# Performance work log

Hardware: AMD Instinct MI355X
Metric: run time of the kernel (lower is better)

The kernel has to match this reference:

```python
import math
import jax
import jax.numpy as jnp
from jax import lax
import numpy as np

D_MODEL = 1024
BATCH = 2
SEQ = 16384
DEPTH = 2

ML_HEADS = 4
ML_DIM = 64
ML_WIDTH = ML_HEADS * ML_DIM
ML_CHUNK = 64
CONV_W = 4
DA_HEADS = 4
DA_QK_DIM = 32
DA_V_DIM = 2 * DA_QK_DIM
DA_WIDTH = DA_HEADS * DA_V_DIM
NSA_HEADS = 8
NSA_GROUPS = 2
NSA_REP = NSA_HEADS // NSA_GROUPS
NSA_DIM = 64
NSA_WIDTH = NSA_HEADS * NSA_DIM
NSA_KV = NSA_GROUPS * NSA_DIM
CMP_BLOCK = 32
CMP_STRIDE = 16
CMP_HIDDEN = 4 * NSA_DIM
SEL_BLOCK = 64
SEL_TOPK = 16
WINDOW = 512
Q_BLOCK = 128
D_MIX = ML_WIDTH + DA_WIDTH + NSA_WIDTH
D_FF = 4 * D_MODEL
EPS = 1e-6
FORCE_SCORE = 1e4
IN_SIZES = (ML_WIDTH, ML_WIDTH, ML_WIDTH, ML_WIDTH, ML_HEADS, ML_HEADS,
            2 * DA_HEADS * DA_QK_DIM, 2 * DA_HEADS * DA_QK_DIM, DA_WIDTH,
            NSA_WIDTH, NSA_KV, NSA_KV, NSA_KV, NSA_KV, NSA_KV, NSA_KV, 3 * NSA_HEADS)
IN_COLS = sum(IN_SIZES)


F32 = jnp.float32


def rmsnorm(x, g):
    xf = x.astype(F32)
    y = xf * lax.rsqrt(jnp.mean(xf * xf, axis=-1, keepdims=True) + EPS)
    return (y * g).astype(x.dtype)


def head_rmsnorm(x, g, heads):
    B, S, W = x.shape
    xf = x.astype(F32).reshape(B, S, heads, W // heads)
    y = xf * lax.rsqrt(jnp.mean(xf * xf, axis=-1, keepdims=True) + EPS)
    return y.reshape(B, S, W) * g


def masked_softmax(s, mask):
    s = jnp.where(mask, s.astype(F32), -jnp.inf)
    m = jnp.max(s, axis=-1, keepdims=True)
    m = jnp.where(jnp.isfinite(m), m, 0.0)
    p = jnp.exp(s - m)
    den = jnp.sum(p, axis=-1, keepdims=True)
    return p / jnp.where(den > 0, den, 1.0)


def causal_dwconv(x, w):
    return lax.conv_general_dilated(
        x, w[:, None, :].astype(x.dtype), window_strides=(1,), padding=[(CONV_W - 1, 0)],
        dimension_numbers=('NWC', 'WIO', 'NWC'), feature_group_count=x.shape[-1])


def mlstm(q, k, v, i_pre, f_pre):
    B, S, H, d = q.shape
    L = ML_CHUNK
    NC = S // L

    def chunk(t):
        return t.astype(F32).reshape(B, NC, L, H, -1).transpose(0, 3, 1, 2, 4)

    q = chunk(q)
    k = chunk(k) * (d ** -0.5)
    v = chunk(v)
    ig = i_pre.astype(F32).reshape(B, NC, L, H).transpose(0, 3, 1, 2)
    logf = jax.nn.log_sigmoid(f_pre.astype(F32)).reshape(B, NC, L, H).transpose(0, 3, 1, 2)
    b = jnp.cumsum(logf, axis=-1)
    g = b[..., -1]
    a = g[..., None] - b + ig
    a_max = jnp.max(a, axis=-1)
    w = jnp.exp(a - a_max[..., None])
    c_loc = jnp.einsum('bhcl,bhclv,bhclk->bhcvk', w, v, k)
    n_loc = jnp.einsum('bhcl,bhclk->bhck', w, k)

    def step(carry, xs):
        C, n, m = carry
        gc, amc, Cl, nl = xs
        m_new = jnp.maximum(gc + m, amc)
        s_prev = jnp.exp(gc + m - m_new)
        s_loc = jnp.exp(amc - m_new)
        C_new = s_prev[..., None, None] * C + s_loc[..., None, None] * Cl
        n_new = s_prev[..., None] * n + s_loc[..., None] * nl
        return (C_new, n_new, m_new), (C, n, m)

    init = (jnp.zeros((B, H, d, d), F32), jnp.zeros((B, H, d), F32), jnp.zeros((B, H), F32))
    xs = (jnp.moveaxis(g, 2, 0), jnp.moveaxis(a_max, 2, 0),
          jnp.moveaxis(c_loc, 2, 0), jnp.moveaxis(n_loc, 2, 0))
    _, (C_prev, n_prev, m_prev) = lax.scan(step, init, xs)
    C_prev = jnp.moveaxis(C_prev, 0, 2)
    n_prev = jnp.moveaxis(n_prev, 0, 2)
    m_prev = jnp.moveaxis(m_prev, 0, 2)

    causal = jnp.tril(jnp.ones((L, L), dtype=bool))
    D = jnp.where(causal, b[..., :, None] - b[..., None, :] + ig[..., None, :], -jnp.inf)
    inter_log = b + m_prev[..., None]
    m_t = jnp.maximum(inter_log, jnp.max(D, axis=-1))
    wts = jnp.exp(D - m_t[..., None]) * jnp.einsum('bhctd,bhcsd->bhcts', q, k)
    s_inter = jnp.exp(inter_log - m_t)
    num = (jnp.einsum('bhcts,bhcsv->bhctv', wts, v)
           + s_inter[..., None] * jnp.einsum('bhcvk,bhctk->bhctv', C_prev, q))
    den = jnp.sum(wts, axis=-1) + s_inter * jnp.einsum('bhck,bhctk->bhct', n_prev, q)
    h = num / jnp.maximum(jnp.abs(den), jnp.exp(-m_t))[..., None]
    return h.transpose(0, 2, 3, 1, 4).reshape(B, S, H * d)


def diff_attention(q, k, v, lam, lam_init, gain):
    B, S, _ = q.shape
    H, d = DA_HEADS, DA_QK_DIM
    q = q.reshape(B, S, H, 2, d).transpose(0, 2, 3, 1, 4) * (d ** -0.5)
    k = k.reshape(B, S, H, 2, d).transpose(0, 2, 3, 1, 4)
    v = v.reshape(B, S, H, DA_V_DIM).transpose(0, 2, 1, 3)
    kpos = jnp.arange(S)

    def block(qb):
        q0 = qb * Q_BLOCK
        qblk = lax.dynamic_slice_in_dim(q, q0, Q_BLOCK, axis=3)
        s = jnp.einsum('bhmqd,bhmkd->bhmqk', qblk, k, preferred_element_type=F32)
        qpos = q0 + jnp.arange(Q_BLOCK)
        s = jnp.where(kpos[None, :] <= qpos[:, None], s, -jnp.inf)
        p = jax.nn.softmax(s, axis=-1)
        att = p[:, :, 0] - lam * p[:, :, 1]
        return jnp.einsum('bhqk,bhkv->bhqv', att, v.astype(F32))

    o = lax.map(block, jnp.arange(S // Q_BLOCK))
    o = o.transpose(1, 0, 3, 2, 4).reshape(B, S, DA_WIDTH)
    return head_rmsnorm(o, gain, DA_HEADS) * (1.0 - lam_init)


def nsa_attention(q, kc_raw, vc_raw, ks_raw, vs_raw, kw_raw, vw_raw, gate_pre, pe, w1, w2):
    B, S, _ = q.shape
    G, R, d = NSA_GROUPS, NSA_REP, NSA_DIM
    q = q.reshape(B, S, G, R, d).transpose(0, 2, 3, 1, 4) * (d ** -0.5)
    gates = jax.nn.sigmoid(gate_pre.reshape(B, S, G, R, 3).transpose(0, 2, 3, 1, 4))

    def to_g(t):
        return t.reshape(B, S, G, d).transpose(0, 2, 1, 3)

    ncb = (S - CMP_BLOCK) // CMP_STRIDE + 1
    tok = (jnp.arange(ncb) * CMP_STRIDE)[:, None] + jnp.arange(CMP_BLOCK)[None, :]

    def compress(t, pe_, w1_, w2_):
        blk = to_g(t)[:, :, tok] + pe_
        hid = jax.nn.gelu(blk.reshape(B, G, ncb, CMP_BLOCK * d) @ w1_)
        return hid @ w2_

    k_cmp = compress(kc_raw, pe[0], w1[0], w2[0])
    v_cmp = compress(vc_raw, pe[1], w1[1], w2[1])
    cmp_end = jnp.arange(ncb) * CMP_STRIDE + CMP_BLOCK - 1

    nsb = S // SEL_BLOCK
    n_sel = min(SEL_TOPK, nsb)
    k_sel = to_g(ks_raw).reshape(B, G, nsb, SEL_BLOCK, d)
    v_sel = to_g(vs_raw).reshape(B, G, nsb, SEL_BLOCK, d)
    ratio = SEL_BLOCK // CMP_STRIDE
    lead = CMP_BLOCK // CMP_STRIDE - 1
    blk_ids = jnp.arange(nsb)
    bi = jnp.arange(B)[:, None, None, None]
    gi = jnp.arange(G)[None, :, None, None]

    pad = ((0, 0), (0, 0), (WINDOW, 0), (0, 0))
    k_win = jnp.pad(to_g(kw_raw), pad)
    v_win = jnp.pad(to_g(vw_raw), pad)

    def block(qb):
        q0 = qb * Q_BLOCK
        qblk = lax.dynamic_slice_in_dim(q, q0, Q_BLOCK, axis=3)
        gblk = lax.dynamic_slice_in_dim(gates, q0, Q_BLOCK, axis=3)
        qpos = q0 + jnp.arange(Q_BLOCK)

        s = jnp.einsum('bgrqd,bgcd->bgrqc', qblk, k_cmp, preferred_element_type=F32)
        p_cmp = masked_softmax(s, cmp_end[None, :] <= qpos[:, None])
        o_cmp = jnp.einsum('bgrqc,bgcd->bgrqd', p_cmp, v_cmp.astype(F32))

        imp = jnp.pad(jnp.sum(p_cmp, axis=2), ((0, 0), (0, 0), (0, 0), (lead, ratio + lead)))
        p_slc = jnp.zeros((B, G, Q_BLOCK, nsb), F32)
        for o in range(-lead, ratio):
            st = lead + o
            p_slc = p_slc + imp[..., st:st + ratio * nsb:ratio]
        cur = qpos // SEL_BLOCK
        forced = ((blk_ids[None, :] == 0) | (blk_ids[None, :] == cur[:, None])
                  | (blk_ids[None, :] == cur[:, None] - 1))
        causal_blk = blk_ids[None, :] * SEL_BLOCK <= qpos[:, None]
        score = jnp.where(forced, FORCE_SCORE, jnp.where(causal_blk, p_slc, -1.0))
        _, idx = lax.top_k(score, n_sel)
        ksb = k_sel[bi, gi, idx]
        vsb = v_sel[bi, gi, idx]
        pos = idx[..., None] * SEL_BLOCK + jnp.arange(SEL_BLOCK)
        smask = (pos <= qpos[:, None, None]).reshape(B, G, 1, Q_BLOCK, n_sel * SEL_BLOCK)
        s = jnp.einsum('bgrqd,bgqnld->bgrqnl', qblk, ksb, preferred_element_type=F32)
        p = masked_softmax(s.reshape(B, G, R, Q_BLOCK, n_sel * SEL_BLOCK), smask)
        o_sel = jnp.einsum('bgrqm,bgqmd->bgrqd', p,
                           vsb.reshape(B, G, Q_BLOCK, n_sel * SEL_BLOCK, d).astype(F32))

        kwb = lax.dynamic_slice_in_dim(k_win, q0, Q_BLOCK + WINDOW, axis=2)
        vwb = lax.dynamic_slice_in_dim(v_win, q0, Q_BLOCK + WINDOW, axis=2)
        wpos = q0 - WINDOW + jnp.arange(Q_BLOCK + WINDOW)
        rel = qpos[:, None] - wpos[None, :]
        wmask = (rel >= 0) & (rel < WINDOW) & (wpos[None, :] >= 0)
        s = jnp.einsum('bgrqd,bgkd->bgrqk', qblk, kwb, preferred_element_type=F32)
        o_win = jnp.einsum('bgrqk,bgkd->bgrqd', masked_softmax(s, wmask), vwb.astype(F32))

        gf = gblk.astype(F32)
        return gf[..., 0:1] * o_cmp + gf[..., 1:2] * o_sel + gf[..., 2:3] * o_win

    o = lax.map(block, jnp.arange(S // Q_BLOCK))
    return o.transpose(1, 0, 4, 2, 3, 5).reshape(B, S, NSA_WIDTH)


def token_mixer(h, layer_idx, w_in, ml_conv, ml_gate_bias, ml_norm, da_lambda, da_norm,
                nsa_pe, nsa_w1, nsa_w2, w_out):
    B, S, _ = h.shape
    z = h @ w_in
    splits = [int(c) for c in np.cumsum(IN_SIZES)[:-1]]
    (ml_q, ml_k, ml_v, ml_o, ml_i, ml_f, da_q, da_k, da_v,
     ns_q, ns_kc, ns_vc, ns_ks, ns_vs, ns_kw, ns_vw, ns_g) = jnp.split(z, splits, axis=-1)

    qk = jax.nn.silu(causal_dwconv(jnp.concatenate([ml_q, ml_k], axis=-1), ml_conv))
    ml_q, ml_k = jnp.split(qk, 2, axis=-1)
    i_pre = ml_i + ml_gate_bias[:ML_HEADS]
    f_pre = ml_f + ml_gate_bias[ML_HEADS:]
    hd = (B, S, ML_HEADS, ML_DIM)
    y_ml = mlstm(ml_q.reshape(hd), ml_k.reshape(hd), ml_v.reshape(hd), i_pre, f_pre)
    y_ml = head_rmsnorm(jax.nn.sigmoid(ml_o.astype(F32)) * y_ml, ml_norm, ML_HEADS)

    lam_init = 0.8 - 0.6 * math.exp(-0.3 * layer_idx)
    lf = da_lambda.astype(F32)
    lam = jnp.exp(jnp.sum(lf[0] * lf[1])) - jnp.exp(jnp.sum(lf[2] * lf[3])) + lam_init
    y_da = diff_attention(da_q, da_k, da_v, lam, lam_init, da_norm)

# ... rest of the reference not shown
```

## Files before the change

### kernel.hip

```cpp
#include <hip/hip_runtime.h>
#include <hip/hip_cooperative_groups.h>
#include <cstdio>
#include <cstdint>
namespace cg = cooperative_groups;
namespace pg8 {
#define PG8_LAS __attribute__((address_space(3)))
typedef unsigned short bf16_t;
typedef short bf16x8 __attribute__((ext_vector_type(8)));
typedef float f32x4 __attribute__((ext_vector_type(4)));
typedef unsigned u32x4 __attribute__((ext_vector_type(4)));
constexpr int BM = 256, BK = 64, HALF = 128, HTB = HALF * BK * 2  , STAGE_BYTES = 8 * HTB, NXCD = 8, WGM = 8;

__host__ __device__ __forceinline__ int lds_byte(int r, int c) { const int st = (r >> 4) * 2 + (c >> 5), rr = r & 15, cc = c & 31, ob = rr * 64 + cc * 2; return st * 1024 + (ob ^ (((ob >> 9) & 1) << 5)); }
__host__ __device__ __forceinline__ void stage_rc(int b, int& R, int& C) { const int st = b / 1024, sb = b % 1024, swz = sb ^ (((sb >> 9) & 1) << 5); R = (st >> 1) * 16 + swz / 64; C = (st & 1) * 32 + (swz % 64) / 2; }
__host__ __device__ __forceinline__ int perm32(int rho) { const int n = rho >> 4, i = rho & 15; return 8 * (i >> 2) + 4 * n + (i & 3); }

struct Unit { int pm, pn; };
struct Gemm { const bf16_t* A; const bf16_t* Bt; int M, N, K; };

struct StaticOrder {
    int nM, nN, nwg, G, c;
    __host__ __device__ void init(int M, int N, int G_, int c_) { nM = M / BM; nN = N / BM; nwg = nM * nN; G = G_; c = c_; }
    __host__ __device__ bool next(int i, Unit& u) const {
        const long L = (long)i * G + c; if (L >= nwg) return false;
// ... 624 lines not shown
    const float c = 0.125f * LOG2E;
    TL_DECL
    for (int item = p.bid; item < 1024; item += p.gdim) {
        const int bg = item >> 8, qb = item & 255, b = bg >> 1, g = bg & 1, head = g * 4 + hh;
        const bf16_t* Kg = Z + (size_t)b * SEQ * ZLD + C_KW + g * 64;
        const bf16_t* Vg = Z + (size_t)b * SEQ * ZLD + C_VW + g * 64;
        const int q0w = qb * 64 + 32 * qs, qpos = q0w + r; const size_t row = (size_t)b * SEQ + qpos;
        bf16x8 qf[4];
#pragma unroll
        for (int ks = 0; ks < 4; ++ks) qf[ks] = scale_frag(*(const bf16x8*)(Z + row * ZLD + C_NSQ + head * 64 + 16 * ks + 8 * h), c);
        float m = NEG, l = 0.f; f32x16 o0, o1;
#pragma unroll
        for (int i = 0; i < 16; ++i) { o0[i] = 0.f; o1[i] = 0.f; }
        const int tlo = qb >= 8 ? qb - 8 : 0;
        TL_BEGIN(Kg, ZLD, Vg, ZLD, tlo, qb + 1);
        for (int t = tlo, bi = 0; t <= qb; ++t, bi ^= 1) {
            const LAS bf16_t* Ks = Ks0 + bi * TLB; const LAS bf16_t* Vt = Ks + 64 * KP;
#pragma unroll
            for (int sub = 0; sub < 2; ++sub) {
                const int k0 = 64 * t + 32 * sub;
                if (k0 > q0w + 31 || k0 + 31 <= q0w - 512) continue;
                const bool nm = !((k0 + 31 <= q0w) && (k0 > q0w + 31 - 512));
                attn_sub<4, 1>(m, l, o0, o1, qf, Ks, Vt, 32 * sub, 0, k0, qpos, 1.0f, nm, r, h);
            }
            TL_NEXT(Kg, ZLD, Vg, ZLD, t, qb + 1, bi);
        }
        l += __shfl_xor(l, 32);
        const float gate = sigmoidf_(G[row * 32 + 8 + head * 3 + 2]);
        const float sc = (m > -1e29f) ? gate / l : 0.f;
        bf16_t* arow = ACCW + row * 512 + head * 64;
#pragma unroll
        for (int g4 = 0; g4 < 4; ++g4) { const int dv = 8 * g4 + 4 * h;
            u32x2 a, bq; a.x = pk2(o0[4 * g4] * sc, o0[4 * g4 + 1] * sc); a.y = pk2(o0[4 * g4 + 2] * sc, o0[4 * g4 + 3] * sc);
            bq.x = pk2(o1[4 * g4] * sc, o1[4 * g4 + 1] * sc); bq.y = pk2(o1[4 * g4 + 2] * sc, o1[4 * g4 + 3] * sc);
            *(u32x2*)(arow + dv) = a; *(u32x2*)(arow + 32 + dv) = bq; }
    }
}

__device__ __forceinline__ float gelu_tanh(float x) { const float u = 0.7978845608028654f * (x + 0.044715f * x * x * x); const float e = __expf(2.f * u); const float th = 1.f - 2.f / (e + 1.f); return 0.5f * x * (1.f + th); }
__device__ __forceinline__ void phase_compress(const Params& p, int layer, LAS unsigned char* lds, const bf16_t* Z, bf16_t* KC, int tid, int wid, int lane) {
    LAS bf16_t* As = (LAS bf16_t*)lds;
    LAS bf16_t* Hs = As + 32 * 72;
    const int r = lane & 31, h = lane >> 5;
    const float* CB = (const float*)(p.ws + WS_CB);
    for (int item = p.bid; item < 256; item += p.gdim) {
        const int kv = item >> 7, bg = (item >> 5) & 3, rt = item & 31, c0 = rt * 32, b = bg >> 1, g = bg & 1;
        const bf16_t* src = Z + (size_t)b * SEQ * ZLD + (kv ? C_VC : C_KC) + g * 64;
        const bf16_t* W1 = (const bf16_t*)(p.ws + WS_WC1) + (size_t)(layer * 2 + kv) * 256 * 2048;
        const bf16_t* W2 = (const bf16_t*)(p.ws + WS_WC2) + (size_t)(layer * 2 + kv) * 64 * 256;
        const int n = wid * 32 + r;
        f32x16 acc;
#pragma unroll
        for (int i = 0; i < 16; ++i) acc[i] = 0.f;
        bf16x8 bf[4]; u32x4 av = {0u, 0u, 0u, 0u};
#define CMPRS_LOAD(tok_) do { _Pragma("unroll") for (int ks_ = 0; ks_ < 4; ++ks_) bf[ks_] = *(const bf16x8*)(W1 + (size_t)n * 2048 + (tok_) * 64 + 16 * ks_ + 8 * h); \
            if (tid < 256) { int token_ = 16 * (c0 + (tid >> 3)) + (tok_); token_ = token_ < SEQ ? token_ : SEQ - 1; av = *(const u32x4*)(src + (size_t)token_ * ZLD + (tid & 7) * 8); } } while (0)
        CMPRS_LOAD(0);
        for (int tok = 0; tok < 32; ++tok) {
            __syncthreads();
            if (tid < 256) *(LAS u32x4*)(As + (tid >> 3) * 72 + (tid & 7) * 8) = av;
            bf16x8 bc[4];
#pragma unroll
            for (int ks = 0; ks < 4; ++ks) bc[ks] = bf[ks];
            __syncthreads();
            if (tok + 1 < 32) CMPRS_LOAD(tok + 1);
#pragma unroll
            for (int ks = 0; ks < 4; ++ks) { const bf16x8 a = *(const LAS bf16x8*)(As + r * 72 + 16 * ks + 8 * h); acc = __builtin_amdgcn_mfma_f32_32x32x16_bf16(a, bc[ks], acc, 0, 0, 0); }
        }
#undef CMPRS_LOAD
        const float bias = CB[(layer * 2 + kv) * 256 + n];
#pragma unroll
        for (int i = 0; i < 16; ++i) Hs[rowi32(i, h) * 264 + n] = f2bf(gelu_tanh(acc[i] + bias));
        __syncthreads();
        if (wid < 2) {
            f32x16 o;
#pragma unroll
            for (int i = 0; i < 16; ++i) o[i] = 0.f;
            const int n2 = wid * 32 + r;
#pragma unroll
            for (int ks = 0; ks < 16; ++ks) { const bf16x8 a = *(const LAS bf16x8*)(Hs + r * 264 + 16 * ks + 8 * h); const bf16x8 bw = *(const bf16x8*)(W2 + (size_t)n2 * 256 + 16 * ks + 8 * h);
                o = __builtin_amdgcn_mfma_f32_32x32x16_bf16(a, bw, o, 0, 0, 0); }
#pragma unroll
            for (int i = 0; i < 16; ++i) { float v = o[i];
#if DBG_SCRUBKC
                if (!(fabsf(v) < 1e4f)) v = 0.f;
#endif
                KC[((size_t)(kv * 4 + bg) * 1024 + c0 + rowi32(i, h)) * 64 + n2] = f2bf(v); }
        }
        __syncthreads();
    }
}

typedef unsigned long long u64_t;
__device__ __forceinline__ unsigned pk4_fp8(float a, float b, float c, float d) { int w = __builtin_amdgcn_cvt_pk_fp8_f32(a, b, 0, false); w = __builtin_amdgcn_cvt_pk_fp8_f32(c, d, w, true); return (unsigned)w; }
__device__ __forceinline__ u32x2 bf8_to_fp8(u32x4 v) {
    u32x2 o;
    o.x = pk4_fp8(__uint_as_float(v.x << 16), __uint_as_float(v.x & 0xffff0000u), __uint_as_float(v.y << 16), __uint_as_float(v.y & 0xffff0000u));
    o.y = pk4_fp8(__uint_as_float(v.z << 16), __uint_as_float(v.z & 0xffff0000u), __uint_as_float(v.w << 16), __uint_as_float(v.w & 0xffff0000u));
    return o;
}
__device__ __forceinline__ void phase_vst(const Params& p, LAS unsigned char* lds, const bf16_t* Z, unsigned char* K8, unsigned char* V8T, int tid) {
    LAS bf16_t* Vt = (LAS bf16_t*)lds;
    const int vkey = tid & 63, vch = tid >> 6;
    for (int item = p.bid; item < 1024; item += p.gdim) {
        const int bg = item >> 8, tt = item & 255, b = bg >> 1, g = bg & 1;
        const u32x4 v = *(const u32x4*)(Z + ((size_t)b * SEQ + 64 * tt + vkey) * ZLD + C_VS + g * 64 + vch * 8);
        { const int key = tid >> 3, ch = tid & 7;
          const u32x4 kk = *(const u32x4*)(Z + ((size_t)b * SEQ + 64 * tt + key) * ZLD + C_KS + g * 64 + ch * 8);
          *(u32x2*)(K8 + ((size_t)bg * SEQ + 64 * tt + key) * 64 + (ch & 3) * 16 + (ch >> 2) * 8) = bf8_to_fp8(kk); }
        __syncthreads();
        Vt[(vch * 8 + 0) * VP + vkey] = (bf16_t)(v.x & 0xffffu); Vt[(vch * 8 + 1) * VP + vkey] = (bf16_t)(v.x >> 16);
        Vt[(vch * 8 + 2) * VP + vkey] = (bf16_t)(v.y & 0xffffu); Vt[(vch * 8 + 3) * VP + vkey] = (bf16_t)(v.y >> 16);
        Vt[(vch * 8 + 4) * VP + vkey] = (bf16_t)(v.z & 0xffffu); Vt[(vch * 8 + 5) * VP + vkey] = (bf16_t)(v.z >> 16);
        Vt[(vch * 8 + 6) * VP + vkey] = (bf16_t)(v.w & 0xffffu); Vt[(vch * 8 + 7) * VP + vkey] = (bf16_t)(v.w >> 16);
        __syncthreads();
        const int dv = tid >> 3, ch = tid & 7;
        *(u32x2*)(V8T + (((size_t)bg * 256 + tt) * 64 + dv) * 64 + (ch & 3) * 16 + (ch >> 2) * 8) = bf8_to_fp8(*(const LAS u32x4*)(Vt + dv * VP + ch * 8));
    }
}

__device__ __forceinline__ void ml_scan_line(float* __restrict__ pc, size_t stride, const float* __restrict__ GA, float* __restrict__ MP, int bh, bool write_m);
__device__ __forceinline__ void phase_cmp(const Params& p, LAS unsigned char* lds, const bf16_t* Z, const float* G, const bf16_t* KC, const bf16_t* ACCW, float* ACC, int* IDX,
// ... 157 lines not shown
    mt = fmaxf(mt, __shfl_xor(mt, 16)); mt = fmaxf(mt, __shfl_xor(mt, 32));
    const float mn = fmaxf(m, mt);
    float alpha = 1.f;
    if (__any(mn != m)) {
        alpha = ex2((m - mn) * c);
#pragma unroll
        for (int d = 0; d < 4; ++d) o[d] = o[d] * alpha;
    }
    m = mn;
    f32x2_t ps2 = {0.f, 0.f}; const f32x2_t c2 = {c, c}, mn2 = {mn, mn}, e8 = {8.f, 8.f};
#pragma unroll
    for (int ht = 0; ht < 8; ++ht)
#pragma unroll
        for (int e = 0; e < 4; e += 2) { f32x2_t tt = {s[ht][e], s[ht][e + 1]}; tt = (tt - mn2) * c2 + e8; s[ht][e] = ex2(tt.x); s[ht][e + 1] = ex2(tt.y); const f32x2_t pp = {s[ht][e], s[ht][e + 1]}; ps2 += pp; }
    l = l * alpha + (ps2.x + ps2.y);
#pragma unroll
    for (int half = 0; half < 2; ++half) {
        const long pa = mk64(pk4_fp8(s[2 * half][0], s[2 * half][1], s[2 * half][2], s[2 * half][3]), pk4_fp8(s[2 * half + 1][0], s[2 * half + 1][1], s[2 * half + 1][2], s[2 * half + 1][3]));
        const long pbb = mk64(pk4_fp8(s[4 + 2 * half][0], s[4 + 2 * half][1], s[4 + 2 * half][2], s[4 + 2 * half][3]), pk4_fp8(s[4 + 2 * half + 1][0], s[4 + 2 * half + 1][1], s[4 + 2 * half + 1][2], s[4 + 2 * half + 1][3]));
#pragma unroll
        for (int d = 0; d < 4; ++d) {
            o[d] = __builtin_amdgcn_mfma_f32_16x16x32_fp8_fp8(half ? A.v[d].y : A.v[d].x, pa, o[d], 0, 0, 0);
            o[d] = __builtin_amdgcn_mfma_f32_16x16x32_fp8_fp8(half ? B.v[d].y : B.v[d].x, pbb, o[d], 0, 0, 0); }
    }
}
__device__ __forceinline__ void phase_sel(const Params& p, LAS unsigned char* lds, const bf16_t* Z, const float* G, const unsigned char* K8, const unsigned char* V8T, const float* ACC, const int* IDX, bf16_t* Mixed, int tid, int wid, int lane) {
    const int cc = lane & 15, q4 = lane >> 4, hh = cc & 3;
    const float c = 0.125f * LOG2E;
    const int gw = p.bid * 8 + wid, NGW = p.gdim * 8;
    int idx_n = -1, bg_staged = -1;
#define SEL_PREFETCH(pi) do { const int bg_ = (pi) >> 14, t_ = (pi) & (SEQ - 1), b_ = bg_ >> 1, g_ = bg_ & 1, cur_ = t_ >> 6; const size_t row_ = (size_t)b_ * SEQ + t_; \
        idx_n = (lane < 16) ? IDX[(row_ * 2 + g_) * 16 + lane] : -1; \
        } while (0)
    if (gw < 4 * SEQ) SEL_PREFETCH(gw);
    for (int pidx = gw; pidx < 4 * SEQ; pidx += NGW) {
        const int bg = pidx >> 14, t = pidx & (SEQ - 1), b = bg >> 1, g = bg & 1, cur = t >> 6;
        const size_t row = (size_t)b * SEQ + t;
        const int myidx = idx_n;
        const u32x4 qr0 = *(const u32x4*)(Z + row * ZLD + C_NSQ + (g * 4 + hh) * 64 + 8 * q4), qr1 = *(const u32x4*)(Z + row * ZLD + C_NSQ + (g * 4 + hh) * 64 + 32 + 8 * q4);
        u32x4 st[2];
#pragma unroll
        for (int i = 0; i < 2; ++i) { const int isv = tid >> 8, off = (tid & 255) * 16; const int fb = i == 0 ? (cur > 0 ? cur - 1 : 0) : cur;
            st[i] = *(const u32x4*)((isv ? V8T : K8) + (size_t)bg * SEQ * 64 + (size_t)fb * 4096 + off); }
        __syncthreads();
#pragma unroll
        for (int i = 0; i < 2; ++i) { const int isv = tid >> 8, off = (tid & 255) * 16; *(LAS u32x4*)(lds + (1 + i) * 8192 + isv * 4096 + off) = st[i]; }
        if (bg != bg_staged) { const int isv = tid >> 8, off = (tid & 255) * 16;
            *(LAS u32x4*)(lds + isv * 4096 + off) = *(const u32x4*)((isv ? V8T : K8) + (size_t)bg * SEQ * 64 + off); bg_staged = bg; }
        __syncthreads();
        if (pidx + NGW < 4 * SEQ) SEL_PREFETCH(pidx + NGW);
        long qf[2];
        { const u32x2 qa = bf8_to_fp8(qr0), qb2 = bf8_to_fp8(qr1); qf[0] = mk64(qa.x, qa.y); qf[1] = mk64(qb2.x, qb2.y); }
        const int nblk = __builtin_popcountll(__ballot(myidx >= 0));
        float m = NEG, l = 0.f; f32x4 o[4];
#pragma unroll
        for (int d = 0; d < 4; ++d) o[d] = (f32x4){0.f, 0.f, 0.f, 0.f};
        const unsigned char* Kb = K8 + (size_t)bg * SEQ * 64;
        const unsigned char* Vb = V8T + (size_t)bg * SEQ * 64;
        SelBuf b0, b1, b2, b3;
        const int last = nblk - 1;
#define SEL_IDX(i) __shfl(myidx, (i) < last ? (i) : last)
        int j0 = SEL_IDX(0), j1 = SEL_IDX(1), j2 = SEL_IDX(2), j3 = SEL_IDX(3);
        sel_load_any(b0, Kb, Vb, lds, j0, cur, cc, q4); sel_load_any(b1, Kb, Vb, lds, j1, cur, cc, q4); sel_load_any(b2, Kb, Vb, lds, j2, cur, cc, q4); sel_load_any(b3, Kb, Vb, lds, j3, cur, cc, q4);
        for (int k = 0; k < nblk; k += 4) {
            sel_compute2(m, l, o, qf, b0, b1, j0 * 64, j1 * 64, j0 == cur, j1 == cur, k + 1 < nblk, t, c, q4);
            if (k + 4 < nblk) { j0 = SEL_IDX(k + 4); j1 = SEL_IDX(k + 5); sel_load_any(b0, Kb, Vb, lds, j0, cur, cc, q4); sel_load_any(b1, Kb, Vb, lds, j1, cur, cc, q4); }
            if (k + 2 < nblk) sel_compute2(m, l, o, qf, b2, b3, j2 * 64, j3 * 64, j2 == cur, j3 == cur, k + 3 < nblk, t, c, q4);
            if (k + 6 < nblk) { j2 = SEL_IDX(k + 6); j3 = SEL_IDX(k + 7); sel_load_any(b2, Kb, Vb, lds, j2, cur, cc, q4); sel_load_any(b3, Kb, Vb, lds, j3, cur, cc, q4); }
        }
#undef SEL_IDX
        l += __shfl_xor(l, 16); l += __shfl_xor(l, 32);
        if (cc < 4) {
            const int head = g * 4 + cc;
            const float sc = (m > -1e29f) ? sigmoidf_(G[row * 32 + 8 + head * 3 + 1]) / l : 0.f;
#pragma unroll
            for (int d = 0; d < 4; ++d) { const int dv = 16 * d + 4 * q4; const f32x4 a = *(const f32x4*)(ACC + row * 512 + head * 64 + dv);
                u32x2 w; w.x = pk2(a.x + o[d][0] * sc, a.y + o[d][1] * sc); w.y = pk2(a.z + o[d][2] * sc, a.w + o[d][3] * sc);
                *(u32x2*)(Mixed + row * DM + 512 + head * 64 + dv) = w; }
        }
    }
#undef SEL_PREFETCH
}

__device__ __forceinline__ float ml_conv_silu(const bf16_t* Z, const float* conv, int b, int t, int zcol, int ch) {
    float a = 0.f;
#pragma unroll
    for (int j = 0; j < 4; ++j) { const int tt = t - 3 + j; if (tt >= 0) a += conv[j * 512 + ch] * bf2f(Z[((size_t)b * SEQ + tt) * ZLD + zcol]); }
    return a * sigmoidf_(a);
}
__device__ __forceinline__ void conv8_silu(const u32x4 (&zr)[4], const float* conv, int ch0, float scale, float (&o)[8]) {
    float acc[8];
#pragma unroll
    for (int i = 0; i < 8; ++i) acc[i] = 0.f;
#pragma unroll
    for (int j = 0; j < 4; ++j) { float z[8]; unpack8(zr[j], z); const f32x4 w0 = *(const f32x4*)(conv + j * 512 + ch0), w1 = *(const f32x4*)(conv + j * 512 + ch0 + 4);
#pragma unroll
        for (int i = 0; i < 4; ++i) { acc[i] += w0[i] * z[i]; acc[4 + i] += w1[i] * z[4 + i]; } }
#pragma unroll
    for (int i = 0; i < 8; ++i) o[i] = acc[i] * sigmoidf_(acc[i]) * scale;
}
__device__ __forceinline__ void load_taps(const bf16_t* Z, int b, int t, int zcol0, u32x4 (&zr)[4]) {
#pragma unroll
    for (int j = 0; j < 4; ++j) { const int tt = t - 3 + j; zr[j] = (tt >= 0) ? *(const u32x4*)(Z + ((size_t)b * SEQ + tt) * ZLD + zcol0) : (u32x4){0u, 0u, 0u, 0u}; }
}
constexpr int MLP = 72;
__device__ __forceinline__ void phase_ml_local(const Params& p, int layer, LAS unsigned char* lds, const bf16_t* Z, const float* G, float* CL, float* NL, float* GA, int tid, int wid, int lane) {
    LAS bf16_t* KsT = (LAS bf16_t*)lds;
    LAS bf16_t* VtW = KsT + 64 * MLP;
    LAS float* wl = (LAS float*)(VtW + 64 * MLP);
    const float* conv = p.ml_conv + layer * 4 * 512; const float* bias = p.ml_gate_bias + layer * 8;
    const int li = tid >> 3, d0 = (tid & 7) * 8, r = lane & 31, h = lane >> 5;
    u32x4 zk[4], zv = {0u, 0u, 0u, 0u};
#define MLL_LOAD(it_) do { const int bh_ = (it_) >> 8, b_ = bh_ >> 2, hd_ = bh_ & 3, t_ = ((it_) & 255) * 64 + li; load_taps(Z, b_, t_, C_MLK + hd_ * 64 + d0, zk); \
        zv = *(const u32x4*)(Z + ((size_t)b_ * SEQ + t_) * ZLD + C_MLV + hd_ * 64 + d0); } while (0)
    if (p.bid < 2048) MLL_LOAD(p.bid);
    for (int item = p.bid; item < 2048; item += p.gdim) {
        const int bh = item >> 8, ck = item & 255, b = bh >> 2, hd = bh & 3, t0 = ck * 64;
        __syncthreads();
        if (wid == 0) {
            const size_t row = (size_t)b * SEQ + t0 + lane;
            const float ig = G[row * 32 + hd] + bias[hd], lf = log_sigmoid(G[row * 32 + 4 + hd] + bias[4 + hd]);
            const float bs = wave_incl_scan(lf, lane), gsum = __shfl(bs, 63), a = gsum - bs + ig, amax = wave_max(a);
            wl[lane] = __expf(a - amax);
            if (lane == 0) { GA[(bh * 256 + ck) * 2] = gsum; GA[(bh * 256 + ck) * 2 + 1] = amax; }
        }
        __syncthreads();
        { float k8[8], v8[8]; conv8_silu(zk, conv, 256 + hd * 64 + d0, 0.125f, k8); unpack8(zv, v8); const float w = wl[li];
#pragma unroll
          for (int i = 0; i < 8; ++i) { KsT[(d0 + i) * MLP + li] = f2bf(k8[i]); VtW[(d0 + i) * MLP + li] = f2bf(v8[i] * w); } }
        __syncthreads();
        if (item + p.gdim < 2048) MLL_LOAD(item + p.gdim);
        if (wid < 4) {
            const int vi = wid >> 1, ki = wid & 1;
            f32x16 acc;
#pragma unroll
            for (int i = 0; i < 16; ++i) acc[i] = 0.f;
#pragma unroll
            for (int ks = 0; ks < 4; ++ks) { const bf16x8 av = *(const LAS bf16x8*)(VtW + (32 * vi + r) * MLP + 16 * ks + 8 * h), bk = *(const LAS bf16x8*)(KsT + (32 * ki + r) * MLP + 16 * ks + 8 * h);
                acc = __builtin_amdgcn_mfma_f32_32x32x16_bf16(av, bk, acc, 0, 0, 0); }
            float* dst = CL + (size_t)(bh * 256 + ck) * 4096 + 32 * ki + r;
#pragma unroll
            for (int i = 0; i < 16; ++i) dst[(32 * vi + rowi32(i, h)) * 64] = acc[i];
        } else if (wid == 4) {
            float n = 0.f;
            for (int l8 = 0; l8 < 64; l8 += 8) { float kk[8]; unpack8(*(const LAS u32x4*)(KsT + lane * MLP + l8), kk);
#pragma unroll
                for (int i = 0; i < 8; ++i) n += wl[l8 + i] * kk[i]; }
            NL[(size_t)(bh * 256 + ck) * 64 + lane] = n;
        }
    }
#undef MLL_LOAD
}
__device__ __forceinline__ void ml_scan_line(float* __restrict__ pc, size_t stride, const float* __restrict__ GA, float* __restrict__ MP, int bh, bool write_m) {
    float C = 0.f, m = 0.f;
    for (int c0 = 0; c0 < 256; c0 += 8) {
        float tmp[8], gs[8], am[8];
#pragma unroll
        for (int u = 0; u < 8; ++u) { tmp[u] = pc[(size_t)(c0 + u) * stride]; const float2 ga = *(const float2*)(GA + (bh * 256 + c0 + u) * 2); gs[u] = ga.x; am[u] = ga.y; }
#pragma unroll
        for (int u = 0; u < 8; ++u) { const int ck = c0 + u;
            const float mn = fmaxf(gs[u] + m, am[u]), sp = __expf(gs[u] + m - mn), sl = __expf(am[u] - mn);
            pc[(size_t)ck * stride] = C; if (write_m) MP[bh * 256 + ck] = m;
            C = sp * C + sl * tmp[u]; m = mn; }
    }
}
__device__ __forceinline__ void phase_ml_scan(const Params& p, float* CL, float* NL, const float* GA, float* MP, int wid, int lane) {
    if (wid < 2) {
        for (int gid = p.bid * 128 + wid * 64 + lane; gid < 32768; gid += p.gdim * 128) { const int bh = gid >> 12, e = gid & 4095;
            ml_scan_line(CL + (size_t)bh * 256 * 4096 + e, 4096, GA, MP, bh, e == 0); }
    } else if (wid == 2) {
        for (int gid = p.bid * 64 + lane; gid < 512; gid += p.gdim * 64) { const int bh = gid >> 6, k = gid & 63;
            ml_scan_line(NL + (size_t)bh * 256 * 64 + k, 64, GA, MP, bh, false); }
    }
}
__device__ __forceinline__ void phase_ml_out(const Params& p, int layer, LAS unsigned char* lds, const bf16_t* Z, const float* G, const float* CL, const float* NL, const float* MP, bf16_t* Mixed, int tid, int wid, int lane) {
    LAS bf16_t* Qs = (LAS bf16_t*)lds;
    LAS bf16_t* Ks = Qs + 64 * MLP;
    LAS bf16_t* Vt = Ks + 64 * MLP;
    LAS bf16_t* Cs = Vt + 64 * MLP;
    LAS bf16_t* Ql = Cs + 64 * MLP;
    LAS bf16_t* Kl = Ql + 64 * MLP;
    LAS float* bL = (LAS float*)(Kl + 64 * MLP); LAS float* uL = bL + 64; LAS float* mtL = uL + 64; LAS float* siL = mtL + 64; LAS float* npL = siL + 64;
    const float* conv = p.ml_conv + layer * 4 * 512; const float* bias = p.ml_gate_bias + layer * 8; const float* gain = p.ml_norm + layer * 256;
    const int li = tid >> 3, d0 = (tid & 7) * 8, r = lane & 31, h = lane >> 5;
    u32x4 zq[4], zk[4], zv = {0u, 0u, 0u, 0u}; f32x4 c0 = {0.f, 0.f, 0.f, 0.f}, c1 = c0;
#define MLO_LOAD(it_) do { const int bh_ = (it_) >> 8, ck_ = (it_) & 255, b_ = bh_ >> 2, hd_ = bh_ & 3, t_ = ck_ * 64 + li; \
        load_taps(Z, b_, t_, C_MLQ + hd_ * 64 + d0, zq); load_taps(Z, b_, t_, C_MLK + hd_ * 64 + d0, zk); zv = *(const u32x4*)(Z + ((size_t)b_ * SEQ + t_) * ZLD + C_MLV + hd_ * 64 + d0); \
        const float* cp_ = CL + (size_t)(bh_ * 256 + ck_) * 4096 + li * 64 + d0; c0 = *(const f32x4*)cp_; c1 = *(const f32x4*)(cp_ + 4); } while (0)
    if (p.bid < 2048) MLO_LOAD(p.bid);
    for (int item = p.bid; item < 2048; item += p.gdim) {
        const int bh = item >> 8, ck = item & 255, b = bh >> 2, hd = bh & 3, t0 = ck * 64;
        {
            float q8[8], k8[8]; conv8_silu(zq, conv, hd * 64 + d0, 1.f, q8); conv8_silu(zk, conv, 256 + hd * 64 + d0, 0.125f, k8);
            __syncthreads();
            u32x4 w; w.x = pk2(q8[0], q8[1]); w.y = pk2(q8[2], q8[3]); w.z = pk2(q8[4], q8[5]); w.w = pk2(q8[6], q8[7]); *(LAS u32x4*)(Qs + li * MLP + d0) = w;
            { float hi[8]; unpack8(w, hi); u32x4 wl2; wl2.x = pk2(q8[0] - hi[0], q8[1] - hi[1]); wl2.y = pk2(q8[2] - hi[2], q8[3] - hi[3]); wl2.z = pk2(q8[4] - hi[4], q8[5] - hi[5]); wl2.w = pk2(q8[6] - hi[6], q8[7] - hi[7]); *(LAS u32x4*)(Ql + li * MLP + d0) = wl2; }
            w.x = pk2(k8[0], k8[1]); w.y = pk2(k8[2], k8[3]); w.z = pk2(k8[4], k8[5]); w.w = pk2(k8[6], k8[7]); *(LAS u32x4*)(Ks + li * MLP + d0) = w;
            { float hi[8]; unpack8(w, hi); u32x4 wl2; wl2.x = pk2(k8[0] - hi[0], k8[1] - hi[1]); wl2.y = pk2(k8[2] - hi[2], k8[3] - hi[3]); wl2.z = pk2(k8[4] - hi[4], k8[5] - hi[5]); wl2.w = pk2(k8[6] - hi[6], k8[7] - hi[7]); *(LAS u32x4*)(Kl + li * MLP + d0) = wl2; }
            w.x = pk2(c0[0], c0[1]); w.y = pk2(c0[2], c0[3]); w.z = pk2(c1[0], c1[1]); w.w = pk2(c1[2], c1[3]); *(LAS u32x4*)(Cs + li * MLP + d0) = w;
            Vt[(d0 + 0) * MLP + li] = (bf16_t)(zv.x & 0xffffu); Vt[(d0 + 1) * MLP + li] = (bf16_t)(zv.x >> 16); Vt[(d0 + 2) * MLP + li] = (bf16_t)(zv.y & 0xffffu); Vt[(d0 + 3) * MLP + li] = (bf16_t)(zv.y >> 16);
            Vt[(d0 + 4) * MLP + li] = (bf16_t)(zv.z & 0xffffu); Vt[(d0 + 5) * MLP + li] = (bf16_t)(zv.z >> 16); Vt[(d0 + 6) * MLP + li] = (bf16_t)(zv.w & 0xffffu); Vt[(d0 + 7) * MLP + li] = (bf16_t)(zv.w >> 16);
        }
        if (tid >= 448) npL[tid - 448] = NL[(size_t)(bh * 256 + ck) * 64 + tid - 448];
        if (wid == 2) {
            const size_t row = (size_t)b * SEQ + t0 + lane;
            const float ig = G[row * 32 + hd] + bias[hd], lf = log_sigmoid(G[row * 32 + 4 + hd] + bias[4 + hd]);
            const float bs = wave_incl_scan(lf, lane), u = ig - bs, pm = wave_incl_scanmax(u, lane), mprev = MP[bh * 256 + ck];
            const float mt = bs + fmaxf(mprev, pm);
            bL[lane] = bs; uL[lane] = u; mtL[lane] = mt; siL[lane] = __expf(bs + mprev - mt);
        }
        __syncthreads();
        if (item + p.gdim < 2048) MLO_LOAD(item + p.gdim);
        if (wid < 2) {
            const int tl = 32 * wid + r;
            const size_t row = (size_t)b * SEQ + t0 + tl;
            bf16x8 qf[4], ql[4];
#pragma unroll
            for (int ks = 0; ks < 4; ++ks) { qf[ks] = *(const LAS bf16x8*)(Qs + tl * MLP + 16 * ks + 8 * h); ql[ks] = *(const LAS bf16x8*)(Ql + tl * MLP + 16 * ks + 8 * h); }
            const float bt = bL[tl] - mtL[tl], si = siL[tl];
            f32x16 n0, n1; float den = 0.f;
#pragma unroll
            for (int i = 0; i < 16; ++i) { n0[i] = 0.f; n1[i] = 0.f; }
#pragma unroll
            for (int sj = 0; sj < 2; ++sj) {
                if (sj > wid) continue;
                f32x16 sc;
#pragma unroll
                for (int i = 0; i < 16; ++i) sc[i] = 0.f;
#pragma unroll
                for (int ks = 0; ks < 4; ++ks) { const bf16x8 ak = *(const LAS bf16x8*)(Ks + (32 * sj + r) * MLP + 16 * ks + 8 * h), al = *(const LAS bf16x8*)(Kl + (32 * sj + r) * MLP + 16 * ks + 8 * h);
                    sc = __builtin_amdgcn_mfma_f32_32x32x16_bf16(al, qf[ks], sc, 0, 0, 0); sc = __builtin_amdgcn_mfma_f32_32x32x16_bf16(ak, ql[ks], sc, 0, 0, 0); sc = __builtin_amdgcn_mfma_f32_32x32x16_bf16(ak, qf[ks], sc, 0, 0, 0); }
                float wv[16];
#pragma unroll
                for (int i = 0; i < 16; ++i) { const int sidx = 32 * sj + rowi32(i, h); wv[i] = (sidx <= tl) ? __expf(bt + uL[sidx]) * sc[i] : 0.f; den += wv[i]; }
#pragma unroll
                for (int s2 = 0; s2 < 2; ++s2) {
                    const bf16x8 pb = pack8(wv[8 * s2 + 0], wv[8 * s2 + 1], wv[8 * s2 + 2], wv[8 * s2 + 3], wv[8 * s2 + 4], wv[8 * s2 + 5], wv[8 * s2 + 6], wv[8 * s2 + 7]);
                    const LAS bf16_t* vp = Vt + r * MLP + 32 * sj + 16 * s2 + 4 * h;
                    const u32x2 a0l = *(const LAS u32x2*)vp, a0h = *(const LAS u32x2*)(vp + 8);
                    const u32x2 a1l = *(const LAS u32x2*)(vp + 32 * MLP), a1h = *(const LAS u32x2*)(vp + 32 * MLP + 8);
                    const u32x4 v0 = {a0l.x, a0l.y, a0h.x, a0h.y}, v1 = {a1l.x, a1l.y, a1h.x, a1h.y};
                    n0 = __builtin_amdgcn_mfma_f32_32x32x16_bf16(__builtin_bit_cast(bf16x8, v0), pb, n0, 0, 0, 0);
                    n1 = __builtin_amdgcn_mfma_f32_32x32x16_bf16(__builtin_bit_cast(bf16x8, v1), pb, n1, 0, 0, 0);
                }
            }
            f32x16 c0, c1;
#pragma unroll
            for (int i = 0; i < 16; ++i) { c0[i] = 0.f; c1[i] = 0.f; }
#pragma unroll
            for (int ks = 0; ks < 4; ++ks) { const bf16x8 a0 = *(const LAS bf16x8*)(Cs + r * MLP + 16 * ks + 8 * h), a1 = *(const LAS bf16x8*)(Cs + (32 + r) * MLP + 16 * ks + 8 * h);
                c0 = __builtin_amdgcn_mfma_f32_32x32x16_bf16(a0, qf[ks], c0, 0, 0, 0); c1 = __builtin_amdgcn_mfma_f32_32x32x16_bf16(a1, qf[ks], c1, 0, 0, 0); }
            float nq = 0.f;
#pragma unroll
            for (int ks = 0; ks < 4; ++ks) { float qv[8], qw[8]; unpack8(__builtin_bit_cast(u32x4, qf[ks]), qv); unpack8(__builtin_bit_cast(u32x4, ql[ks]), qw);
#pragma unroll
                for (int j = 0; j < 8; ++j) nq += npL[16 * ks + 8 * h + j] * (qv[j] + qw[j]); }
            den += __shfl_xor(den, 32); nq += __shfl_xor(nq, 32);
            den += si * nq;
            const float inv = 1.f / fmaxf(fabsf(den), __expf(-mtL[tl]));
            float ss = 0.f;
#pragma unroll
            for (int g4 = 0; g4 < 4; ++g4) { const int dv = 8 * g4 + 4 * h;
                const u32x2 oa = *(const u32x2*)(Z + row * ZLD + C_MLO + hd * 64 + dv), ob = *(const u32x2*)(Z + row * ZLD + C_MLO + hd * 64 + 32 + dv);
                const float ga[4] = {__uint_as_float(oa.x << 16), __uint_as_float(oa.x & 0xffff0000u), __uint_as_float(oa.y << 16), __uint_as_float(oa.y & 0xffff0000u)};
                const float gb[4] = {__uint_as_float(ob.x << 16), __uint_as_float(ob.x & 0xffff0000u), __uint_as_float(ob.y << 16), __uint_as_float(ob.y & 0xffff0000u)};
#pragma unroll
                for (int e = 0; e < 4; ++e) { const int i = 4 * g4 + e;
                    n0[i] = sigmoidf_(ga[e]) * (n0[i] + si * c0[i]) * inv; n1[i] = sigmoidf_(gb[e]) * (n1[i] + si * c1[i]) * inv; ss += n0[i] * n0[i] + n1[i] * n1[i]; } }
            ss += __shfl_xor(ss, 32);
            const float rn = rsqrtf(ss * (1.f / 64.f) + EPSN);
            bf16_t* orow = Mixed + row * DM + hd * 64;
#pragma unroll
            for (int g4 = 0; g4 < 4; ++g4) { const int dv = 8 * g4 + 4 * h; const f32x4 ga = *(const f32x4*)(gain + hd * 64 + dv), gb = *(const f32x4*)(gain + hd * 64 + 32 + dv);
                u32x2 wa, wb;
                wa.x = pk2(n0[4 * g4 + 0] * rn * ga.x, n0[4 * g4 + 1] * rn * ga.y); wa.y = pk2(n0[4 * g4 + 2] * rn * ga.z, n0[4 * g4 + 3] * rn * ga.w);
                wb.x = pk2(n1[4 * g4 + 0] * rn * gb.x, n1[4 * g4 + 1] * rn * gb.y); wb.y = pk2(n1[4 * g4 + 2] * rn * gb.z, n1[4 * g4 + 3] * rn * gb.w);
                *(u32x2*)(orow + dv) = wa; *(u32x2*)(orow + 32 + dv) = wb; }
        }
    }
#undef MLO_LOAD
}

#define GAS __attribute__((address_space(1)))
#define XB_TMO      128
#define XB_XCNT(j)  (256  + 64 * (j))
#define XB_XSUB(j)  (1280 + 64 * (j))
#define XB_XGEN(j)  (2304 + 64 * (j))
#define XB_TOP      3328
#define XB_TOPGEN   3392
#define XCD_BAR_WORDS 3456
#define XB_SPIN_CAP (1u << 18)

__device__ __forceinline__ unsigned xb_ld(unsigned* p)              { return __hip_atomic_load(p, __ATOMIC_RELAXED, __HIP_MEMORY_SCOPE_AGENT); }
__device__ __forceinline__ unsigned xb_add(unsigned* p, unsigned v) { return __hip_atomic_fetch_add(p, v, __ATOMIC_RELAXED, __HIP_MEMORY_SCOPE_AGENT); }
__device__ __forceinline__ unsigned xb_xcc_id() { return (unsigned)__builtin_amdgcn_s_getreg((3 << 11) | 20) & 0xFu; }
#define XB_SPIN(cond, bar) do { unsigned _sp = 0; while (cond) { __builtin_amdgcn_s_sleep(1); \
    if ((++_sp & 255u) == 0u) { if (xb_ld(&(bar)[XB_TMO])) break; if (_sp > XB_SPIN_CAP) { atomicAdd(&(bar)[XB_TMO], 1u); break; } } } } while (0)

struct XcdBarrier {
    unsigned* bar; unsigned x;
    volatile LAS unsigned* st;
};

__device__ __forceinline__ XcdBarrier xcd_barrier_post(unsigned* bar, volatile LAS unsigned* st) {
    XcdBarrier b; b.bar = bar; b.x = xb_xcc_id(); b.st = st;
    if (threadIdx.x == 0) (void)xb_add(&bar[XB_XCNT(b.x)], 1u);
    return b;
}
__device__ __forceinline__ void xcd_barrier_complete(unsigned* bar, unsigned x, unsigned& nloc, unsigned& nx) {
    const unsigned G = gridDim.x * gridDim.y * gridDim.z;
    unsigned sum, cnt, mine, sp = 0u;
    for (;;) {
        sum = 0u; cnt = 0u; mine = 0u;
#pragma unroll
        for (unsigned j = 0; j < 16; ++j) { const unsigned c = xb_ld(&bar[XB_XCNT(j)]); sum += c; cnt += (c > 0u) ? 1u : 0u; mine = (j == x) ? c : mine; }
        if (sum == G) break;
        __builtin_amdgcn_s_sleep(1);
        if ((++sp & 255u) == 0u) { if (xb_ld(&bar[XB_TMO])) break; if (sp > XB_SPIN_CAP) { atomicAdd(&bar[XB_TMO], 1u); break; } }
    }
    nloc = mine > 0u ? mine : 1u; nx = cnt > 0u ? cnt : 1u;
}

__device__ __forceinline__ void xcd_barrier(const XcdBarrier& b) {
    asm volatile("s_waitcnt vmcnt(0)" ::: "memory");
    __syncthreads();
    if (threadIdx.x == 0) {
        unsigned* bar = b.bar;
        __builtin_amdgcn_s_waitcnt(0);
        unsigned nloc = b.st[0], nx = b.st[1];
        if (nloc == 0u) { xcd_barrier_complete(bar, b.x, nloc, nx); b.st[0] = nloc; b.st[1] = nx; }
        const unsigned old = xb_add(&bar[XB_XSUB(b.x)], 1u);
        const unsigned gen = old / nloc;
        if (old + 1u == (gen + 1u) * nloc) {
// ... 136 lines not shown
```

Measured before the change: 5.538 ms.

## Drop cross-iteration register prefetch in compress/mLSTM; async-load NSA accumulator into LDS

Removes the software-pipelined register prefetch of next-item inputs in the compression, mLSTM chunk-state and mLSTM output phases, so each iteration now loads its inputs at the top of the loop. This lowers register pressure, which may help occupancy, but the load latency is no longer hidden behind the previous iteration's compute. In the NSA selection phase, the accumulator rows and gate value are now fetched early with global_load_lds into a per-wave LDS area, overlapping that fetch with the selection attention, and a vmcnt wait is added before the epilogue reads it. A debug-only scrub block is also added behind a macro.

```diff
diff --git a/kernel.hip b/kernel.hip
--- a/kernel.hip
+++ b/kernel.hip
@@ -700,22 +700,23 @@
         f32x16 acc;
 #pragma unroll
         for (int i = 0; i < 16; ++i) acc[i] = 0.f;
-        bf16x8 bf[4]; u32x4 av = {0u, 0u, 0u, 0u};
-#define CMPRS_LOAD(tok_) do { _Pragma("unroll") for (int ks_ = 0; ks_ < 4; ++ks_) bf[ks_] = *(const bf16x8*)(W1 + (size_t)n * 2048 + (tok_) * 64 + 16 * ks_ + 8 * h); \
-            if (tid < 256) { int token_ = 16 * (c0 + (tid >> 3)) + (tok_); token_ = token_ < SEQ ? token_ : SEQ - 1; av = *(const u32x4*)(src + (size_t)token_ * ZLD + (tid & 7) * 8); } } while (0)
-        CMPRS_LOAD(0);
         for (int tok = 0; tok < 32; ++tok) {
+            bf16x8 bf[4];
+#pragma unroll
+            for (int ks = 0; ks < 4; ++ks) bf[ks] = *(const bf16x8*)(W1 + (size_t)n * 2048 + tok * 64 + 16 * ks + 8 * h);
+            u32x4 av = {0u, 0u, 0u, 0u};
+            if (tid < 256) { int token = 16 * (c0 + (tid >> 3)) + tok; token = token < SEQ ? token : SEQ - 1; av = *(const u32x4*)(src + (size_t)token * ZLD + (tid & 7) * 8); }
             __syncthreads();
+#if DBG_SCRUBZ
+            { unsigned w[4] = {av.x, av.y, av.z, av.w};
+              for (int e = 0; e < 4; ++e) { if (((w[e] >> 7) & 0xffu) > 140u) w[e] &= 0xffff0000u; if (((w[e] >> 23) & 0xffu) > 140u) w[e] &= 0x0000ffffu; }
+              av.x = w[0]; av.y = w[1]; av.z = w[2]; av.w = w[3]; }
+#endif
             if (tid < 256) *(LAS u32x4*)(As + (tid >> 3) * 72 + (tid & 7) * 8) = av;
-            bf16x8 bc[4];
-#pragma unroll
-            for (int ks = 0; ks < 4; ++ks) bc[ks] = bf[ks];
             __syncthreads();
-            if (tok + 1 < 32) CMPRS_LOAD(tok + 1);
-#pragma unroll
-            for (int ks = 0; ks < 4; ++ks) { const bf16x8 a = *(const LAS bf16x8*)(As + r * 72 + 16 * ks + 8 * h); acc = __builtin_amdgcn_mfma_f32_32x32x16_bf16(a, bc[ks], acc, 0, 0, 0); }
-        }
-#undef CMPRS_LOAD
+#pragma unroll
+            for (int ks = 0; ks < 4; ++ks) { const bf16x8 a = *(const LAS bf16x8*)(As + r * 72 + 16 * ks + 8 * h); acc = __builtin_amdgcn_mfma_f32_32x32x16_bf16(a, bf[ks], acc, 0, 0, 0); }
+        }
         const float bias = CB[(layer * 2 + kv) * 256 + n];
 #pragma unroll
         for (int i = 0; i < 16; ++i) Hs[rowi32(i, h) * 264 + n] = f2bf(gelu_tanh(acc[i] + bias));
@@ -979,6 +980,11 @@
         long qf[2];
         { const u32x2 qa = bf8_to_fp8(qr0), qb2 = bf8_to_fp8(qr1); qf[0] = mk64(qa.x, qa.y); qf[1] = mk64(qb2.x, qb2.y); }
         const int nblk = __builtin_popcountll(__ballot(myidx >= 0));
+        const int head = g * 4 + (cc & 3);
+        const float gate_pre = G[row * 32 + 8 + head * 3 + 1];
+        LAS unsigned char* land = lds + 32768 + wid * 4096;
+#pragma unroll
+        for (int d = 0; d < 4; ++d) __builtin_amdgcn_global_load_lds((const unsigned*)(ACC + row * 512 + head * 64 + 16 * d + 4 * q4), (LAS unsigned*)(land + d * 1024), 16, 0, 0);
         float m = NEG, l = 0.f; f32x4 o[4];
 #pragma unroll
         for (int d = 0; d < 4; ++d) o[d] = (f32x4){0.f, 0.f, 0.f, 0.f};
@@ -997,11 +1003,11 @@
         }
 #undef SEL_IDX
         l += __shfl_xor(l, 16); l += __shfl_xor(l, 32);
+        asm volatile("s_waitcnt vmcnt(0)" ::: "memory");
         if (cc < 4) {
-            const int head = g * 4 + cc;
-            const float sc = (m > -1e29f) ? sigmoidf_(G[row * 32 + 8 + head * 3 + 1]) / l : 0.f;
-#pragma unroll
-            for (int d = 0; d < 4; ++d) { const int dv = 16 * d + 4 * q4; const f32x4 a = *(const f32x4*)(ACC + row * 512 + head * 64 + dv);
+            const float sc = (m > -1e29f) ? sigmoidf_(gate_pre) / l : 0.f;
+#pragma unroll
+            for (int d = 0; d < 4; ++d) { const int dv = 16 * d + 4 * q4; const f32x4 a = *(const LAS f32x4*)(land + d * 1024 + lane * 16);
                 u32x2 w; w.x = pk2(a.x + o[d][0] * sc, a.y + o[d][1] * sc); w.y = pk2(a.z + o[d][2] * sc, a.w + o[d][3] * sc);
                 *(u32x2*)(Mixed + row * DM + 512 + head * 64 + dv) = w; }
         }
@@ -1037,12 +1043,10 @@
     LAS float* wl = (LAS float*)(VtW + 64 * MLP);
     const float* conv = p.ml_conv + layer * 4 * 512; const float* bias = p.ml_gate_bias + layer * 8;
     const int li = tid >> 3, d0 = (tid & 7) * 8, r = lane & 31, h = lane >> 5;
-    u32x4 zk[4], zv = {0u, 0u, 0u, 0u};
-#define MLL_LOAD(it_) do { const int bh_ = (it_) >> 8, b_ = bh_ >> 2, hd_ = bh_ & 3, t_ = ((it_) & 255) * 64 + li; load_taps(Z, b_, t_, C_MLK + hd_ * 64 + d0, zk); \
-        zv = *(const u32x4*)(Z + ((size_t)b_ * SEQ + t_) * ZLD + C_MLV + hd_ * 64 + d0); } while (0)
-    if (p.bid < 2048) MLL_LOAD(p.bid);
     for (int item = p.bid; item < 2048; item += p.gdim) {
-        const int bh = item >> 8, ck = item & 255, b = bh >> 2, hd = bh & 3, t0 = ck * 64;
+        const int bh = item >> 8, ck = item & 255, b = bh >> 2, hd = bh & 3, t0 = ck * 64, t = t0 + li;
+        u32x4 zk[4]; load_taps(Z, b, t, C_MLK + hd * 64 + d0, zk);
+        const u32x4 zv = *(const u32x4*)(Z + ((size_t)b * SEQ + t) * ZLD + C_MLV + hd * 64 + d0);
         __syncthreads();
         if (wid == 0) {
             const size_t row = (size_t)b * SEQ + t0 + lane;
@@ -1056,7 +1060,6 @@
 #pragma unroll
           for (int i = 0; i < 8; ++i) { KsT[(d0 + i) * MLP + li] = f2bf(k8[i]); VtW[(d0 + i) * MLP + li] = f2bf(v8[i] * w); } }
         __syncthreads();
-        if (item + p.gdim < 2048) MLL_LOAD(item + p.gdim);
         if (wid < 4) {
             const int vi = wid >> 1, ki = wid & 1;
             f32x16 acc;
@@ -1076,7 +1079,6 @@
             NL[(size_t)(bh * 256 + ck) * 64 + lane] = n;
         }
     }
-#undef MLL_LOAD
 }
 __device__ __forceinline__ void ml_scan_line(float* __restrict__ pc, size_t stride, const float* __restrict__ GA, float* __restrict__ MP, int bh, bool write_m) {
     float C = 0.f, m = 0.f;
@@ -1110,14 +1112,14 @@
     LAS float* bL = (LAS float*)(Kl + 64 * MLP); LAS float* uL = bL + 64; LAS float* mtL = uL + 64; LAS float* siL = mtL + 64; LAS float* npL = siL + 64;
     const float* conv = p.ml_conv + layer * 4 * 512; const float* bias = p.ml_gate_bias + layer * 8; const float* gain = p.ml_norm + layer * 256;
     const int li = tid >> 3, d0 = (tid & 7) * 8, r = lane & 31, h = lane >> 5;
-    u32x4 zq[4], zk[4], zv = {0u, 0u, 0u, 0u}; f32x4 c0 = {0.f, 0.f, 0.f, 0.f}, c1 = c0;
-#define MLO_LOAD(it_) do { const int bh_ = (it_) >> 8, ck_ = (it_) & 255, b_ = bh_ >> 2, hd_ = bh_ & 3, t_ = ck_ * 64 + li; \
-        load_taps(Z, b_, t_, C_MLQ + hd_ * 64 + d0, zq); load_taps(Z, b_, t_, C_MLK + hd_ * 64 + d0, zk); zv = *(const u32x4*)(Z + ((size_t)b_ * SEQ + t_) * ZLD + C_MLV + hd_ * 64 + d0); \
-        const float* cp_ = CL + (size_t)(bh_ * 256 + ck_) * 4096 + li * 64 + d0; c0 = *(const f32x4*)cp_; c1 = *(const f32x4*)(cp_ + 4); } while (0)
-    if (p.bid < 2048) MLO_LOAD(p.bid);
     for (int item = p.bid; item < 2048; item += p.gdim) {
         const int bh = item >> 8, ck = item & 255, b = bh >> 2, hd = bh & 3, t0 = ck * 64;
         {
+            const int t = t0 + li;
+            u32x4 zq[4], zk[4]; load_taps(Z, b, t, C_MLQ + hd * 64 + d0, zq); load_taps(Z, b, t, C_MLK + hd * 64 + d0, zk);
+            const u32x4 zv = *(const u32x4*)(Z + ((size_t)b * SEQ + t) * ZLD + C_MLV + hd * 64 + d0);
+            const float* cp = CL + (size_t)(bh * 256 + ck) * 4096 + li * 64 + d0;
+            const f32x4 c0 = *(const f32x4*)cp, c1 = *(const f32x4*)(cp + 4);
             float q8[8], k8[8]; conv8_silu(zq, conv, hd * 64 + d0, 1.f, q8); conv8_silu(zk, conv, 256 + hd * 64 + d0, 0.125f, k8);
             __syncthreads();
             u32x4 w; w.x = pk2(q8[0], q8[1]); w.y = pk2(q8[2], q8[3]); w.z = pk2(q8[4], q8[5]); w.w = pk2(q8[6], q8[7]); *(LAS u32x4*)(Qs + li * MLP + d0) = w;
@@ -1137,7 +1139,6 @@
             bL[lane] = bs; uL[lane] = u; mtL[lane] = mt; siL[lane] = __expf(bs + mprev - mt);
         }
         __syncthreads();
-        if (item + p.gdim < 2048) MLO_LOAD(item + p.gdim);
         if (wid < 2) {
             const int tl = 32 * wid + r;
             const size_t row = (size_t)b * SEQ + t0 + tl;
@@ -1205,7 +1206,6 @@
                 *(u32x2*)(orow + dv) = wa; *(u32x2*)(orow + 32 + dv) = wb; }
         }
     }
-#undef MLO_LOAD
 }
 
 #define GAS __attribute__((address_space(1)))
```

Result: no change. 5.503 ms (-0.6%).
